# Performance work log

Measured on AMD Instinct MI355X. Metric: run time of the kernel, lower is better.

## Reference

```python
"""Hybrid parallel-head-group backbone block for a latent diffusion / flow-matching generator.

Each layer: adaLN modulation -> RMSNorm -> one combined input projection whose columns feed three head groups
(multi-head latent attention with 2-D axial rotary key, 2-D neighbourhood attention with relative position bias,
Fourier token mixing) -> concatenation -> one output projection -> gated residual; then adaLN -> RMSNorm -> gated
MLP with centred depthwise convolution -> gated residual. Context tokens are an un-noised prefix processed by the
same weights (modulated by c_ctx), reading only context tokens; latent tokens read latent + context tokens.

Inputs: x (BATCH, SEQ, D_MODEL), c (BATCH, D_MODEL), ctx (BATCH, CTX_LEN, D_MODEL), c_ctx (D_MODEL,),
per-layer weights stacked on a leading DEPTH axis, g_final (D_MODEL,).
Output: latent stream (BATCH, SEQ, D_MODEL).
"""
import jax, jax.numpy as jnp
from jax import lax
import numpy as np

D_MODEL = 2048
BATCH = 4
SEQ = 4096
DEPTH = 2

GRID_W = 64
CTX_LEN = 256
EPS = 1e-6

MLA_HEADS = 8
MLA_NOPE = 128
MLA_ROPE = 64
MLA_V = 128
MLA_Q_RANK = 512
MLA_KV_RANK = 512
MLA_SCALE = (MLA_NOPE + MLA_ROPE) ** -0.5
ROPE_BASE = 10000.0

NA_HEADS = 4
NA_HEAD_DIM = 128
NA_KH = 8
NA_KW = 16
NA_SCALE = NA_HEAD_DIM ** -0.5

FN_GROUPS = 4
FN_CH = 128

MLA_WIDTH = MLA_HEADS * MLA_V
NA_WIDTH = NA_HEADS * NA_HEAD_DIM
FN_WIDTH = FN_GROUPS * FN_CH
MIX_WIDTH = MLA_WIDTH + NA_WIDTH + FN_WIDTH
IN_SPLITS = (MLA_Q_RANK, MLA_KV_RANK, MLA_ROPE, NA_WIDTH, NA_WIDTH, NA_WIDTH, FN_WIDTH)
IN_COLS = sum(IN_SPLITS)

D_FF = 5632
CONV_W = 3
Q_BLOCK = 128


def rmsnorm(x, g):
    xf = x.astype(jnp.float32)
    y = xf * lax.rsqrt(jnp.mean(xf * xf, axis=-1, keepdims=True) + EPS)
    return (y * g.astype(jnp.float32)).astype(x.dtype)


def split_columns(u):
    offs = np.cumsum(IN_SPLITS)[:-1].tolist()
    return jnp.split(u, offs, axis=-1)


def axial_angles(rows, cols):
    n = MLA_ROPE // 4
    freqs = ROPE_BASE ** (-jnp.arange(n, dtype=jnp.float32) / n)
    ang_r = rows.astype(jnp.float32)[:, None, None] * freqs
    ang_c = cols.astype(jnp.float32)[:, None, None] * freqs
    return ang_r, ang_c


def rotate(x, ang):
    n = x.shape[-1] // 2
    x1, x2 = x[..., :n], x[..., n:]
    cos, sin = jnp.cos(ang).astype(x.dtype), jnp.sin(ang).astype(x.dtype)
    return jnp.concatenate([x1 * cos - x2 * sin, x2 * cos + x1 * sin], axis=-1)


def axial_rope(x, ang_r, ang_c):
    h = x.shape[-1] // 2
    return jnp.concatenate([rotate(x[..., :h], ang_r), rotate(x[..., h:], ang_c)], axis=-1)


def mla_qkv(c_q, c_kv, k_r, g_q, w_uq, g_kv, w_ukv, angles):
    B, L, _ = c_q.shape
    q = (rmsnorm(c_q, g_q) @ w_uq).reshape(B, L, MLA_HEADS, MLA_NOPE + MLA_ROPE)
    kv = (rmsnorm(c_kv, g_kv) @ w_ukv).reshape(B, L, MLA_HEADS, MLA_NOPE + MLA_V)
    q_nope, q_rope = q[..., :MLA_NOPE], q[..., MLA_NOPE:]
    k_nope, v = kv[..., :MLA_NOPE], kv[..., MLA_NOPE:]
    k_rope = k_r[:, :, None, :]
    if angles is not None:
        q_rope = axial_rope(q_rope, *angles)
        k_rope = axial_rope(k_rope, *angles)
    q = jnp.concatenate([q_nope, q_rope], axis=-1)
    k = jnp.concatenate([k_nope, jnp.broadcast_to(k_rope, (B, L, MLA_HEADS, MLA_ROPE))], axis=-1)
    return q, k, v


def blocked_attention(q, k, v, scale):
    B, L, H, dq = q.shape
    dv = v.shape[-1]
    nb = L // Q_BLOCK
    qb = q.reshape(B, nb, Q_BLOCK, H, dq).transpose(1, 0, 2, 3, 4)

    def one_block(qi):
        s = jnp.einsum('bqhd,bkhd->bhqk', qi, k, preferred_element_type=jnp.float32) * scale
        p = jax.nn.softmax(s, axis=-1).astype(v.dtype)
        return jnp.einsum('bhqk,bkhd->bqhd', p, v)

    o = lax.map(one_block, qb)
    return o.transpose(1, 0, 2, 3, 4).reshape(B, L, H * dv)


def neighborhood_attention(q, k, v, k_ctx, v_ctx, rpb):
    B, S, H, d = q.shape
    rows = S // GRID_W
    kh = min(NA_KH, rows)
    qg = q.reshape(B, rows, GRID_W, H, d)
    kg = k.reshape(B, rows, GRID_W, H, d)
    vg = v.reshape(B, rows, GRID_W, H, d)
    w_idx = jnp.arange(GRID_W)
    col_start = jnp.clip(w_idx - NA_KW // 2, 0, GRID_W - NA_KW)
    col_idx = col_start[:, None] + jnp.arange(NA_KW)
    rel_col = col_idx - w_idx[:, None] + (NA_KW - 1)
    nwin = kh * NA_KW

    def one_row(r):
        rs = jnp.clip(r - kh // 2, 0, rows - kh)
        q_r = lax.dynamic_index_in_dim(qg, r, axis=1, keepdims=False)
        k_rows = lax.dynamic_slice_in_dim(kg, rs, kh, axis=1)
        v_rows = lax.dynamic_slice_in_dim(vg, rs, kh, axis=1)
        k_win = k_rows[:, :, col_idx]
        v_win = v_rows[:, :, col_idx]
        rel_row = rs + jnp.arange(kh) - r + (NA_KH - 1)
        bias = rpb[:, rel_row[None, :, None], rel_col[:, None, :]]
        s_win = jnp.einsum('bwhd,bawjhd->bhwaj', q_r, k_win, preferred_element_type=jnp.float32) * NA_SCALE
        s_win = s_win + bias.astype(jnp.float32)
        s_ctx = jnp.einsum('bwhd,bchd->bhwc', q_r, k_ctx, preferred_element_type=jnp.float32) * NA_SCALE
        s = jnp.concatenate([s_win.reshape(B, H, GRID_W, nwin), s_ctx], axis=-1)
        p = jax.nn.softmax(s, axis=-1).astype(v.dtype)
        p_win = p[..., :nwin].reshape(B, H, GRID_W, kh, NA_KW)
        p_ctx = p[..., nwin:]
        return (jnp.einsum('bhwaj,bawjhd->bwhd', p_win, v_win)
                + jnp.einsum('bhwc,bchd->bwhd', p_ctx, v_ctx))

    o = lax.map(one_row, jnp.arange(rows))
    return o.transpose(1, 0, 2, 3, 4).reshape(B, S, H * d)


def fourier_mix(f, w_fnet):
    B, L, _ = f.shape
    fg = f.reshape(B, L, FN_GROUPS, FN_CH).astype(jnp.float32)
    spec = jnp.fft.fft2(fg, axes=(1, 3), norm='ortho').real.astype(f.dtype)
    return jnp.einsum('blgc,gcd->blgd', spec, w_fnet).reshape(B, L, FN_WIDTH)


def conv_ffn(h, w_up, conv_w, conv_b, w_down):
    L = h.shape[1]
    u = h @ w_up
    up = jnp.pad(u, ((0, 0), (CONV_W // 2, CONV_W // 2), (0, 0)))
    u = sum(up[:, j:j + L] * conv_w[j] for j in range(CONV_W)) + conv_b
    gate, val = jnp.split(u, 2, axis=-1)
    return (jax.nn.silu(gate) * val) @ w_down


def heads(t, n_heads):
    B, L, _ = t.shape
    return t.reshape(B, L, n_heads, -1)


def setup_inputs(seed: int = 0) -> dict:
    key = jax.random.key(seed)
    ks = jax.random.split(key, 24)
    D = D_MODEL

    def nrm(k, shape, scale):
        return jax.random.normal(k, shape, jnp.float32) * scale

    return {
        'x': nrm(ks[0], (BATCH, SEQ, D), 1.0),
        'c': nrm(ks[1], (BATCH, D), 1.0),
        'ctx': nrm(ks[2], (BATCH, CTX_LEN, D), 1.0),
        'c_ctx': nrm(ks[3], (D,), 1.0),
        'w_mod': nrm(ks[4], (DEPTH, D, 6 * D), D ** -0.5),
        'b_mod': nrm(ks[5], (DEPTH, 6 * D), 0.02),
        'g_attn': 1.0 + nrm(ks[6], (DEPTH, D), 0.02),
        'g_ffn': 1.0 + nrm(ks[7], (DEPTH, D), 0.02),
        'w_in': nrm(ks[8], (DEPTH, D, IN_COLS), D ** -0.5),
        'g_q': 1.0 + nrm(ks[9], (DEPTH, MLA_Q_RANK), 0.02),
        'w_uq': nrm(ks[10], (DEPTH, MLA_Q_RANK, MLA_HEADS * (MLA_NOPE + MLA_ROPE)), MLA_Q_RANK ** -0.5),
        'g_kv': 1.0 + nrm(ks[11], (DEPTH, MLA_KV_RANK), 0.02),
        'w_ukv': nrm(ks[12], (DEPTH, MLA_KV_RANK, MLA_HEADS * (MLA_NOPE + MLA_V)), MLA_KV_RANK ** -0.5),
        'na_rpb': nrm(ks[13], (DEPTH, NA_HEADS, 2 * NA_KH - 1, 2 * NA_KW - 1), 0.1),
        'w_fnet': nrm(ks[14], (DEPTH, FN_GROUPS, FN_CH, FN_CH), FN_CH ** -0.5),
        'w_out': nrm(ks[15], (DEPTH, MIX_WIDTH, D), MIX_WIDTH ** -0.5),
        'w_up': nrm(ks[16], (DEPTH, D, 2 * D_FF), D ** -0.5),
        'conv_w': nrm(ks[17], (DEPTH, CONV_W, 2 * D_FF), CONV_W ** -0.5),
        'conv_b': nrm(ks[18], (DEPTH, 2 * D_FF), 0.02),
        'w_down': nrm(ks[19], (DEPTH, D_FF, D), D_FF ** -0.5),
        'g_final': 1.0 + nrm(ks[20], (D,), 0.02),
    }


def reference(x, c, ctx, c_ctx, w_mod, b_mod, g_attn, g_ffn, w_in, g_q, w_uq, g_kv, w_ukv,
              na_rpb, w_fnet, w_out, w_up, conv_w, conv_b, w_down, g_final):
    S = x.shape[1]
    pos = jnp.arange(S)
    angles = axial_angles(pos // GRID_W, pos % GRID_W)
    xc = ctx
    mod_in = jax.nn.silu(c)
    modc_in = jax.nn.silu(c_ctx)

    for l in range(DEPTH):
        ctx_out = l < DEPTH - 1
        sh1, sc1, gt1, sh2, sc2, gt2 = jnp.split((mod_in @ w_mod[l] + b_mod[l])[:, None, :], 6, axis=-1)
        csh1, csc1, cgt1, csh2, csc2, cgt2 = jnp.split(modc_in @ w_mod[l] + b_mod[l], 6, axis=-1)

        h = rmsnorm(x, g_attn[l]) * (1 + sc1) + sh1
        hc = rmsnorm(xc, g_attn[l]) * (1 + csc1) + csh1
        cq, ckv, kr, qn, kn, vn, f = split_columns(h @ w_in[l])
        cq_c, ckv_c, kr_c, qn_c, kn_c, vn_c, f_c = split_columns(hc @ w_in[l])

        q_m, k_m, v_m = mla_qkv(cq, ckv, kr, g_q[l], w_uq[l], g_kv[l], w_ukv[l], angles)
        q_mc, k_mc, v_mc = mla_qkv(cq_c, ckv_c, kr_c, g_q[l], w_uq[l], g_kv[l], w_ukv[l], None)
        o_mla = blocked_attention(q_m, jnp.concatenate([k_m, k_mc], axis=1),
                                  jnp.concatenate([v_m, v_mc], axis=1), MLA_SCALE)
        kn_c, vn_c = heads(kn_c, NA_HEADS), heads(vn_c, NA_HEADS)
        o_na = neighborhood_attention(heads(qn, NA_HEADS), heads(kn, NA_HEADS), heads(vn, NA_HEADS),
                                      kn_c, vn_c, na_rpb[l])
        o_fn = fourier_mix(f, w_fnet[l])
        x = x + gt1 * (jnp.concatenate([o_mla, o_na, o_fn], axis=-1) @ w_out[l])

        if ctx_out:
            o_mla_c = blocked_attention(q_mc, k_mc, v_mc, MLA_SCALE)
            o_na_c = blocked_attention(heads(qn_c, NA_HEADS), kn_c, vn_c, NA_SCALE)
            o_fn_c = fourier_mix(f_c, w_fnet[l])
            xc = xc + cgt1 * (jnp.concatenate([o_mla_c, o_na_c, o_fn_c], axis=-1) @ w_out[l])

        h2 = rmsnorm(x, g_ffn[l]) * (1 + sc2) + sh2
        x = x + gt2 * conv_ffn(h2, w_up[l], conv_w[l], conv_b[l], w_down[l])
        if ctx_out:
            h2c = rmsnorm(xc, g_ffn[l]) * (1 + csc2) + csh2
            xc = xc + cgt2 * conv_ffn(h2c, w_up[l], conv_w[l], conv_b[l], w_down[l])

    return rmsnorm(x, g_final)
```

## Files before the change

### kernel.hip

```cpp
#include <hip/hip_runtime.h>
#include <hip/hip_cooperative_groups.h>
#include <cstdio>
namespace cg = cooperative_groups;

#define LAS __attribute__((address_space(3)))
#define GAS __attribute__((address_space(1)))
template <class T> __device__ __forceinline__ T* as_global(T* p) { return p; }
#define DI __device__ __forceinline__
typedef unsigned short bf16_t;
typedef short bf16x8 __attribute__((ext_vector_type(8)));
typedef short s16x4 __attribute__((ext_vector_type(4)));
typedef float f32x4 __attribute__((ext_vector_type(4)));
typedef float f32x2 __attribute__((ext_vector_type(2)));
typedef float f32x16 __attribute__((ext_vector_type(16)));
typedef unsigned u32x4 __attribute__((ext_vector_type(4)));
typedef unsigned u32x2 __attribute__((ext_vector_type(2)));
typedef __bf16 bfv2 __attribute__((ext_vector_type(2)));

constexpr int D = 2048, NB = 4, SEQ = 4096, CTXL = 256, ML = NB * SEQ, MC = NB * CTXL, MT = ML + MC;
constexpr int INC = 3136, UC = 3328;
constexpr int U_CQ = 0, U_CKV = 512, U_QN = 1024, U_KN = 1536, U_VN = 2048, U_F = 2560, U_KR = 3072;
constexpr int DFF = 5632, KEYS = SEQ + CTXL;
constexpr float EPS = 1e-6f, LOG2E = 1.4426950408889634f;
constexpr int NT = 512;
constexpr int LDS_BYTES = 136 * 1024;

constexpr size_t al(size_t x) { return (x + 255) & ~(size_t)255; }
constexpr size_t WS_WIN = 0;
constexpr size_t WS_WUQ = WS_WIN + al((size_t)2 * UC * D * 2);
constexpr size_t WS_WUKV = WS_WUQ + al((size_t)2 * 1536 * 512 * 2);
constexpr size_t WS_WOUT = WS_WUKV + al((size_t)2 * 4096 * 512 * 2);
constexpr size_t WS_WUP = WS_WOUT + al((size_t)2 * D * D * 2);
constexpr size_t WS_WDN = WS_WUP + al((size_t)2 * 2 * DFF * D * 2);
constexpr size_t WS_WC = WS_WDN + al((size_t)2 * D * DFF * 2);
constexpr size_t WS_DFTC = WS_WC + al((size_t)2 * 1024 * 512 * 2);
constexpr size_t WS_TRIG = WS_DFTC + al((size_t)256 * 512 * 2);
constexpr size_t WS_ROPE = WS_TRIG + al(4096 * 8);
constexpr size_t WS_MOD = WS_ROPE + al(64 * 16 * 8);
constexpr size_t WS_CTR = WS_MOD + al((size_t)2 * 5 * 12288 * 4);
constexpr size_t WS_X = WS_CTR + 256;
constexpr size_t WS_H = WS_X + al((size_t)MT * D * 4);
constexpr size_t H_ROWS = 1 + MT + 256;
constexpr size_t WS_CAT = WS_H + al(H_ROWS * D * 2);
constexpr size_t WS_YTC = WS_CAT + al((size_t)MT * D * 2);
constexpr size_t WS_U = WS_YTC + al((size_t)2048 * 512 * 2);
constexpr size_t WS_SSQ = WS_U + al((size_t)MT * UC * 2);
constexpr size_t WS_Q = WS_SSQ + al((size_t)MT * 16 * 4);
constexpr size_t WS_KN = WS_Q + al((size_t)MT * 1536 * 2);
constexpr size_t WS_VT = WS_KN + al((size_t)MT * 1024 * 2);
constexpr size_t WS_VNT = WS_VT + al((size_t)32 * 128 * KEYS * 2);
constexpr size_t WS_YT = WS_VNT + al((size_t)16 * 128 * KEYS * 2);
constexpr size_t WS_END = WS_YT + al((size_t)2048 * 8192 * 2);
constexpr size_t WS_ACT = WS_U;
static_assert(WS_ACT + (size_t)MT * DFF * 2 <= WS_END, "ACT alias");
static_assert((size_t)4096 * 8192 * 2 <= H_ROWS * D * 2, "DFT alias");
static_assert(WS_END <= (size_t)805306368, "workspace");

struct Params { const float* in[21]; float* out; unsigned char* ws; };

DI unsigned pk2(float a, float b) { f32x2 v = {a, b}; bfv2 r = __builtin_convertvector(v, bfv2); return __builtin_bit_cast(unsigned, r); }
DI bf16_t f2bf(float a) { return (bf16_t)(pk2(a, 0.f) & 0xffffu); }
DI float shx(float v, int m, int lane) { return __builtin_bit_cast(float, __builtin_amdgcn_ds_bpermute((lane ^ m) << 2, __builtin_bit_cast(int, v))); }
DI float sq4(f32x4 v) { return (v[0] * v[0] + v[1] * v[1]) + (v[2] * v[2] + v[3] * v[3]); }
DI u32x4 pk8(f32x4 a, f32x4 b) { u32x4 w; w.x = pk2(a[0], a[1]); w.y = pk2(a[2], a[3]); w.z = pk2(b[0], b[1]); w.w = pk2(b[2], b[3]); return w; }

namespace pg8 {
constexpr int BM = 256, BK = 64, HALF = 128, HTB = HALF * BK * 2, STAGE_BYTES = 8 * HTB;
DI int lds_byte(int r, int c) { const int st = (r >> 4) * 2 + (c >> 5), rr = r & 15, cc = c & 31, ob = rr * 64 + cc * 2; return st * 1024 + (ob ^ (((ob >> 9) & 1) << 5)); }
DI void stage_rc(int b, int& R, int& C) { const int st = b / 1024, sb = b % 1024, swz = sb ^ (((sb >> 9) & 1) << 5); R = (st >> 1) * 16 + swz / 64; C = (st & 1) * 32 + (swz % 64) / 2; }
DI int perm32(int rho) { const int n = rho >> 4, i = rho & 15; return 8 * (i >> 2) + 4 * n + (i & 3); }
struct Unit { int pm, pn; };
struct Gemm { const bf16_t* A; const bf16_t* Bt; int lda, ldb, K; int conv; };

struct Sched {
    int nM, nN, cnt, G, c, i0, start;
    DI void init(int nM_, int nN_, int G_, int c_, int start_) { nM = nM_; nN = nN_; cnt = nM * nN; G = G_; c = c_; start = start_;
        i0 = (start_ > c_) ? (start_ - c_ + G_ - 1) / G_ : 0; }
    DI bool next(int i, Unit& u) const {
        const long L = (long)(i0 + i) * G + c - start; if (L >= cnt) return false;
        const int w = (int)L, nig = 8 * nN, gid = w / nig, fm = gid * 8, gsz = (nM - fm) < 8 ? (nM - fm) : 8;
        u.pm = fm + ((w % nig) % gsz); u.pn = (w % nig) / gsz; return true;
    }
};
struct OneUnit { Unit u; bool has; DI bool next(int i, Unit& o) const { o = u; return has && i == 0; } };

template <class Epi, class SchedT>
DI void gemm_phase(LAS unsigned char* lds, const Gemm g, const SchedT& S, const Epi& E) {
    int tid = threadIdx.x; asm volatile("" : "+v"(tid));
// ... 63 lines not shown
            PG8_BAR; PG8_WAIT_L(0); PG8_MMA(0, 1, At, B1); PG8_BAR;
            PG8_LDA(At, 1, 1); PG8_STAGE(PG8_SA(1, 0), a3, voffA);
            PG8_BAR; PG8_WAIT_L(0); PG8_MMA(1, 0, At, B0); PG8_BAR; PG8_SCHED;
            PG8_STAGE(PG8_SB(1, 1), b3 + hstepB, voffB);
            PG8_WAIT_V(6); PG8_BAR; PG8_MMA(1, 1, At, B1); PG8_BAR;
        }
        { int fr2 = fr, fq2 = fq, wr2 = wr, wc2 = wc; asm volatile("" : "+v"(fr2), "+v"(fq2), "+s"(wr2), "+s"(wc2));
          E(acc, cur, wr2, wc2, fr2, fq2); }
        if (has_next) mk_voff();
        if (!has_next) break;
#pragma unroll
        for (int a = 0; a < 2; ++a)
#pragma unroll
            for (int b = 0; b < 2; ++b)
#pragma unroll
                for (int m = 0; m < 4; ++m)
#pragma unroll
                    for (int n = 0; n < 2; ++n) acc[a][b][m][n] = (f32x4){0.f, 0.f, 0.f, 0.f};
        cur = nxt; cA = nA; cB = nB; ++ui;
    }
    PG8_WAIT_V(0);
    if (wr == 0) PG8_BAR;
    PG8_BAR;
#undef PG8_SA
#undef PG8_SB
#undef PG8_STAGE
#undef PG8_LDA
#undef PG8_LDB
#undef PG8_MMA
#undef PG8_WAIT_V
#undef PG8_WAIT_L
#undef PG8_BAR
#undef PG8_SCHED
}
}
using pg8::Unit;
typedef const f32x4 (&AccRef)[2][2][4][2];

DI void row_bk(int row, int& b, int& key) { if (row < ML) { b = row >> 12; key = row & 4095; } else { const int rc = row - ML; b = rc >> 8; key = SEQ + (rc & 255); } }
DI void rope8(f32x4& v0, f32x4& v1, int row, int axis, int fq, int lane, const f32x2* rope) {
    const int l = row & 4095, pos = axis ? (l & 63) : (l >> 6);
    const f32x2* t = rope + pos * 16 + 8 * (fq & 1);
    const float sgn = (fq < 2) ? -1.f : 1.f;
#pragma unroll
    for (int j = 0; j < 4; ++j) {
        const float p0 = shx(v0[j], 32, lane), p1 = shx(v1[j], 32, lane);
        const f32x2 c0 = t[j], c1 = t[4 + j];
        v0[j] = v0[j] * c0.x + sgn * p0 * c0.y; v1[j] = v1[j] * c1.x + sgn * p1 * c1.y;
    }
}

struct EpiU {
    static constexpr bool PERM = true;
    bf16_t* U; float* ssq; bf16_t* VnT; const f32x2* rope; float qscale;
    DI void operator()(AccRef acc, const Unit& u, int wr, int wc, int fr, int fq) const {
        const int pn = u.pn, rowb = u.pm * 256 + wr * 64 + fr;
        if (pn == 8 || pn == 9) {
#pragma unroll
            for (int ai = 0; ai < 2; ++ai)
#pragma unroll
                for (int m = 0; m < 4; ++m) { int b, key; row_bk(rowb + ai * 128 + m * 16, b, key);
#pragma unroll
                    for (int bj = 0; bj < 2; ++bj) { const int hn = 2 * (pn - 8) + bj;
#pragma unroll
                        for (int n = 0; n < 2; ++n) { bf16_t* dst = VnT + ((size_t)((b * 4 + hn) * 128 + 32 * wc + 8 * fq + 4 * n)) * KEYS + key;
#pragma unroll
                            for (int j = 0; j < 4; ++j) dst[(size_t)j * KEYS] = f2bf(acc[ai][bj][m][n][j]); } } }
            return;
        }
        const float sc = (pn == 4 || pn == 5) ? qscale : 1.f;
#pragma unroll
        for (int ai = 0; ai < 2; ++ai)
#pragma unroll
            for (int m = 0; m < 4; ++m) { const int row = rowb + ai * 128 + m * 16; float ss = 0.f;
#pragma unroll
                for (int bj = 0; bj < 2; ++bj) { f32x4 v0 = acc[ai][bj][m][0] * sc, v1 = acc[ai][bj][m][1] * sc;
                    if (pn == 12 && bj == 0 && wc < 2 && row < ML) rope8(v0, v1, row, wc & 1, fq, fq * 16 + fr, rope);
                    ss += sq4(v0) + sq4(v1);
                    *(u32x4*)(U + (size_t)row * UC + 256 * pn + 128 * bj + 32 * wc + 8 * fq) = pk8(v0, v1); }
                if (pn < 4) { ss += shx(ss, 16, fq * 16 + fr); ss += shx(ss, 32, fq * 16 + fr); if (fq == 0) ssq[(size_t)row * 16 + pn * 4 + wc] = ss; } }
    }
};
DI float row_rstd(const float* ssq, int row, int which) { const f32x4 a = *(const f32x4*)(ssq + (size_t)row * 16 + which * 8), b = *(const f32x4*)(ssq + (size_t)row * 16 + which * 8 + 4);
    const float s = ((a[0] + a[1]) + (a[2] + a[3])) + ((b[0] + b[1]) + (b[2] + b[3])); return __builtin_amdgcn_rsqf(s * (1.f / 512.f) + EPS); }
struct EpiQ {
    static constexpr bool PERM = true;
    bf16_t* Q; const float* ssq; const f32x2* rope; float scale;
    DI void operator()(AccRef acc, const Unit& u, int wr, int wc, int fr, int fq) const {
        const int rowb = u.pm * 256 + wr * 64 + fr;
#pragma unroll
        for (int ai = 0; ai < 2; ++ai)
#pragma unroll
            for (int m = 0; m < 4; ++m) { const int row = rowb + ai * 128 + m * 16; const float rs = row_rstd(ssq, row, 0) * scale;
#pragma unroll
                for (int bj = 0; bj < 2; ++bj) { const int c32 = 256 * u.pn + 128 * bj + 32 * wc; f32x4 v0 = acc[ai][bj][m][0] * rs, v1 = acc[ai][bj][m][1] * rs;
                    if (((c32 >> 6) % 3) == 2 && row < ML) rope8(v0, v1, row, (c32 >> 5) & 1, fq, fq * 16 + fr, rope);
                    *(u32x4*)(Q + (size_t)row * 1536 + c32 + 8 * fq) = pk8(v0, v1); } }
    }
};
struct EpiKV {
    static constexpr bool PERM = true;
    bf16_t* KN; bf16_t* VT; const float* ssq;
    DI void operator()(AccRef acc, const Unit& u, int wr, int wc, int fr, int fq) const {
        const int pn = u.pn, rowb = u.pm * 256 + wr * 64 + fr;
#pragma unroll
        for (int ai = 0; ai < 2; ++ai)
#pragma unroll
            for (int m = 0; m < 4; ++m) { const int row = rowb + ai * 128 + m * 16; const float rs = row_rstd(ssq, row, 1); int b, key; row_bk(row, b, key);
#pragma unroll
                for (int bj = 0; bj < 2; ++bj) {
                    if (pn < 4) { *(u32x4*)(KN + (size_t)row * 1024 + 256 * pn + 128 * bj + 32 * wc + 8 * fq) = pk8(acc[ai][bj][m][0] * rs, acc[ai][bj][m][1] * rs); }
                    else { const int h = 2 * (pn - 4) + bj;
#pragma unroll
                        for (int n = 0; n < 2; ++n) { bf16_t* dst = VT + ((size_t)((b * 8 + h) * 128 + 32 * wc + 8 * fq + 4 * n)) * KEYS + key;
#pragma unroll
                            for (int j = 0; j < 4; ++j) dst[(size_t)j * KEYS] = f2bf(acc[ai][bj][m][n][j] * rs); } } } }
    }
};
struct EpiY {
    static constexpr bool PERM = true;
    bf16_t* YT; bf16_t* YTc;
    DI void operator()(AccRef acc, const Unit& u, int wr, int wc, int fr, int fq) const {
        const int g = u.pm;
#pragma unroll
        for (int ai = 0; ai < 2; ++ai)
#pragma unroll
            for (int m = 0; m < 4; ++m) { const int d = 64 * wr + 16 * m + fr;
#pragma unroll
                for (int bj = 0; bj < 2; ++bj) { const int tok = 256 * u.pn + 128 * bj + 32 * wc + 8 * fq; const u32x4 w = pk8(acc[ai][bj][m][0], acc[ai][bj][m][1]);
                    if (tok < ML) { const int b = tok >> 12, l = tok & 4095; *(u32x4*)(YT + ((size_t)((b * 4 + g) * 128 + d)) * 8192 + ai * 4096 + l) = w; }
                    else { const int tc = tok - ML, b = tc >> 8, l = tc & 255; *(u32x4*)(YTc + ((size_t)((b * 4 + g) * 128 + d)) * 512 + ai * 256 + l) = w; } } }
    }
};
struct EpiF {
    static constexpr bool PERM = true;
    bf16_t* CAT; int ctx;
    DI void operator()(AccRef acc, const Unit& u, int wr, int wc, int fr, int fq) const {
        const int b = u.pn >> 1;
#pragma unroll
        for (int ai = 0; ai < 2; ++ai)
#pragma unroll
            for (int m = 0; m < 4; ++m) { const int lp = u.pm * 256 + 128 * ai + 64 * wr + 16 * m + fr; const int row = ctx ? (ML + b * 256 + lp) : (b * 4096 + lp);
#pragma unroll
                for (int bj = 0; bj < 2; ++bj) { const int g = 2 * (u.pn & 1) + bj;
                    *(u32x4*)(CAT + (size_t)row * D + 1536 + g * 128 + 32 * wc + 8 * fq) = pk8(acc[ai][bj][m][0], acc[ai][bj][m][1]); } }
    }
};
struct EpiRes {
    static constexpr bool PERM = false;
    const float* xl; const float* xc; float* out; const float* gate;
    DI void operator()(AccRef acc, const Unit& u, int wr, int wc, int fr, int fq) const {
        const int row0 = u.pm * 256; const int midx = row0 < ML ? (row0 >> 12) : 4;
        const float* src = row0 < ML ? xl : (xc - (size_t)ML * D);
        const float* gp = gate + (size_t)midx * 12288;
        const int col0 = u.pn * 256 + wc * 32 + 4 * fq;
        f32x4 gv[2][2];
#pragma unroll
        for (int bj = 0; bj < 2; ++bj)
#pragma unroll
            for (int n = 0; n < 2; ++n) gv[bj][n] = *(const f32x4*)(gp + col0 + bj * 128 + n * 16);
#pragma unroll
        for (int ai = 0; ai < 2; ++ai)
#pragma unroll
            for (int m = 0; m < 4; ++m) { const size_t off = (size_t)(row0 + wr * 64 + fr + ai * 128 + m * 16) * D + col0;
#pragma unroll
                for (int bj = 0; bj < 2; ++bj)
#pragma unroll
                    for (int n = 0; n < 2; ++n) { const f32x4 xv = *(const f32x4*)(src + off + bj * 128 + n * 16);
                        *(f32x4*)(out + off + bj * 128 + n * 16) = xv + gv[bj][n] * acc[ai][bj][m][n]; }
                asm volatile("" ::: "memory"); }
    }
};
DI float dpp_ror1(float v) { return __builtin_bit_cast(float, __builtin_amdgcn_update_dpp(0, __builtin_bit_cast(int, v), 0x121, 0xf, 0xf, false)); }
DI float dpp_ror15(float v) { return __builtin_bit_cast(float, __builtin_amdgcn_update_dpp(0, __builtin_bit_cast(int, v), 0x12f, 0xf, 0xf, false)); }
struct EpiConv {
    static constexpr bool PERM = true;
    bf16_t* ACT; const float* cw; const float* cb; int Mq;
    DI void operator()(AccRef acc, const Unit& u, int wr, int wc, int fr, int fq) const {
#pragma unroll
        for (int n = 0; n < 2; ++n) {
            const int cg_ = 128 * u.pn + 32 * wc + 8 * fq + 4 * n;
#pragma unroll
            for (int ai = 0; ai < 2; ++ai) {
                const int tok0 = 248 * u.pm - 1 + 62 * (2 * ai + wr);
                f32x4 o[4];
// ... 21 lines not shown
                    }
                }
#pragma unroll
                for (int m = 0; m < 4; ++m) { const int li = 16 * m + fr, tok = tok0 + li;
                    if (li >= 1 && li <= 62 && tok < Mq) { u32x2 v; v.x = pk2(o[m][0], o[m][1]); v.y = pk2(o[m][2], o[m][3]);
                        *(u32x2*)(ACT + (size_t)tok * DFF + cg_) = v; } }
            }
        }
    }
};

struct Frame {
    LAS unsigned char* lds; unsigned char* ldsg; int tid, lane, wave, G, vcu;
    const Params& P; unsigned char* ws;
    DI const float* inp(int i) const { return as_global(P.in[i]); }
    DI float* outp() const { return as_global(P.out); }
    DI int nrep(int d) const { int n = 1 + d; asm volatile("" : "+s"(n)); return n; }
    DI void refresh() { int t = threadIdx.x; asm volatile("" : "+v"(t)); tid = t; lane = t & 63; wave = __builtin_amdgcn_readfirstlane(t >> 6);
        long z = 0; asm volatile("" : "+s"(z)); ws = P.ws + z;
        int g = gridDim.x, bx = blockIdx.x; asm volatile("" : "+s"(g), "+s"(bx)); G = g; vcu = (g % 8 == 0) ? (bx % 8) * (g / 8) + bx / 8 : bx; }
};

DI void p_mod(const Frame& F) {
    LAS float* sv = (LAS float*)F.lds; LAS float* red = sv + 5 * 2048;
    const float* c = F.inp(1); const float* cc = F.inp(3);
    for (int i = F.tid; i < 5 * 2048; i += NT) { const int r = i >> 11, k = i & 2047; const float v = r < 4 ? c[r * 2048 + k] : cc[k]; sv[i] = v / (1.f + __expf(-v)); }
    __syncthreads();
    float* mod = (float*)(F.ws + WS_MOD);
    for (int tile = F.vcu; tile < 768; tile += F.G) {
        const int l = tile / 384, colb = (tile % 384) * 32, cl = F.tid & 31, kg = F.tid >> 5;
        const float* w = F.inp(4) + (size_t)l * 2048 * 12288 + colb + cl;
        float a0 = 0.f, a1 = 0.f, a2 = 0.f, a3 = 0.f, a4 = 0.f;
#pragma unroll 16
        for (int k = kg * 128; k < kg * 128 + 128; ++k) { const float wv = __builtin_nontemporal_load(w + (size_t)k * 12288); a0 += sv[k] * wv; a1 += sv[2048 + k] * wv; a2 += sv[4096 + k] * wv; a3 += sv[6144 + k] * wv; a4 += sv[8192 + k] * wv; }
        LAS float* rp = red + (kg * 32 + cl) * 5; rp[0] = a0; rp[1] = a1; rp[2] = a2; rp[3] = a3; rp[4] = a4;
        __syncthreads();
        if (F.tid < 160) { const int r = F.tid >> 5; float s = 0.f;
#pragma unroll
            for (int q = 0; q < 16; ++q) s += red[(q * 32 + cl) * 5 + r];
            mod[(size_t)(l * 5 + r) * 12288 + colb + cl] = s + F.inp(5)[l * 12288 + colb + cl]; }
        __syncthreads();
    }
}
DI void p_tables(const Frame& F) {
    const int gt = F.vcu * NT + F.tid, gn = F.G * NT;
    LAS f32x2* t4096 = (LAS f32x2*)F.lds;
    __syncthreads();
    for (int i = F.tid; i < 4096; i += NT) { f32x2 v; v.x = cospif((float)i / 2048.f); v.y = sinpif((float)i / 2048.f); t4096[i] = v; }
    __syncthreads();
    f32x2* rope = (f32x2*)(F.ws + WS_ROPE);
    for (int i = gt; i < 1024; i += gn) { const int pos = i >> 4, k = i & 15; const float fr = powf(10000.f, -(float)k / 16.f); const float a = (float)pos * fr; f32x2 v; v.x = cosf(a); v.y = sinf(a); rope[i] = v; }
    if (gt < 32) ((unsigned*)(F.ws + WS_CTR))[gt] = 0u;
    if (F.tid == 0) *(float**)(F.ws + WS_CTR + 128) = F.outp();
    bf16_t* dc = (bf16_t*)F.outp() + (size_t)4096 * 8192;
    for (int i = gt; i < 256 * 512; i += gn) { const int lp = i >> 9, cc = i & 511, part = cc >> 8, l = cc & 255; const f32x2 t = t4096[((lp * l) & 255) * 16];
        dc[i] = f2bf((part ? -t.y : t.x) * (1.f / 16.f)); }
    bf16_t* wc = (bf16_t*)(F.ws + WS_WC); const float* wf = F.inp(14);
    for (int i = gt; i < 2 * 4 * 2 * 128 * 128; i += gn) {
        const int d = i & 127, cch = (i >> 7) & 127, part = (i >> 14) & 1, g = (i >> 15) & 3, l = i >> 17;
        const float* wp = wf + ((size_t)(l * 4 + g) * 128) * 128 + d; float sacc = 0.f;
        for (int c2 = 0; c2 < 128; ++c2) { const f32x2 t = t4096[((cch * c2) & 127) * 32]; sacc += (part ? t.y : t.x) * wp[(size_t)c2 * 128]; }
        sacc *= 0.08838834764831845f;
        bf16_t* row = wc + ((size_t)l * 1024 + (g * 2 + part) * 128 + d) * 512;
#pragma unroll
        for (int g2 = 0; g2 < 4; ++g2) row[g2 * 128 + cch] = (g2 == g) ? f2bf(sacc) : (bf16_t)0;
    }
    bf16_t* dft = (bf16_t*)F.outp();
    for (int ch = gt; ch < 4096 * 1024; ch += gn) { const int lp = ch >> 10, c8 = ch & 1023, part = c8 >> 9, l0 = (c8 & 511) * 8; f32x4 a, b;
#pragma unroll
        for (int j = 0; j < 4; ++j) { const f32x2 t0 = t4096[(lp * (l0 + j)) & 4095], t1 = t4096[(lp * (l0 + 4 + j)) & 4095];
            a[j] = (part ? -t0.y : t0.x) * (1.f / 64.f); b[j] = (part ? -t1.y : t1.x) * (1.f / 64.f); }
        *(u32x4*)(dft + (size_t)lp * 8192 + part * 4096 + l0) = pk8(a, b); }
    __syncthreads();
}
struct CvDesc { const float* src; const float* kscale; bf16_t* dst; int K, Nsrc, Ndst, mapid, ntiles; };
DI int cv_map(int mapid, int n) {
    if (mapid == 1) return n < 1024 ? n : (n < 3072 ? n + 64 : (n < 3136 ? n - 2048 : -1));
    if (mapid == 2) { const int which = n >> 10, h = (n >> 7) & 7, j = n & 127; return h * 256 + which * 128 + j; }
    if (mapid == 3) { const int pn = n >> 8, bj = (n >> 7) & 1, q = n & 127; return bj * DFF + pn * 128 + q; }
    return n;
}
DI CvDesc cv_desc(const Frame& F, int m) {
    const int l = m / 6, j = m % 6; CvDesc d; d.kscale = nullptr; d.mapid = 0;
    if (j == 0) { d.src = F.inp(8) + (size_t)l * D * INC; d.K = D; d.Nsrc = INC; d.dst = (bf16_t*)(F.ws + WS_WIN) + (size_t)l * UC * D; d.Ndst = UC; d.mapid = 1; }
    else if (j == 1) { d.src = F.inp(10) + (size_t)l * 512 * 1536; d.K = 512; d.Nsrc = 1536; d.dst = (bf16_t*)(F.ws + WS_WUQ) + (size_t)l * 1536 * 512; d.Ndst = 1536; d.kscale = F.inp(9) + l * 512; }
    else if (j == 2) { d.src = F.inp(12) + (size_t)l * 512 * 2048; d.K = 512; d.Nsrc = 2048; d.dst = (bf16_t*)(F.ws + WS_WUKV) + (size_t)l * 2048 * 512; d.Ndst = 2048; d.kscale = F.inp(11) + l * 512; d.mapid = 2; }
    else if (j == 3) { d.src = F.inp(15) + (size_t)l * D * D; d.K = D; d.Nsrc = D; d.dst = (bf16_t*)(F.ws + WS_WOUT) + (size_t)l * D * D; d.Ndst = D; }
    else if (j == 4) { d.src = F.inp(16) + (size_t)l * D * 2 * DFF; d.K = D; d.Nsrc = 2 * DFF; d.dst = (bf16_t*)(F.ws + WS_WUP) + (size_t)l * 2 * DFF * D; d.Ndst = 2 * DFF; d.mapid = 3; }
    else { d.src = F.inp(19) + (size_t)l * DFF * D; d.K = DFF; d.Nsrc = D; d.dst = (bf16_t*)(F.ws + WS_WDN) + (size_t)l * D * DFF; d.Ndst = D; }
    d.ntiles = (d.Ndst / 128) * (d.K / 64); return d;
}
struct CvTile { const float* src; const float* kscale; bf16_t* dst; int K, Nsrc, sc0, sc1, n0, k0; bool ok; };
DI CvTile cv_tile(const Frame& F, int t) {
    CvTile r; r.ok = false;
    for (int m = 0; m < 12; ++m) { const CvDesc d = cv_desc(F, m);
        if (t < d.ntiles) { const int ntn = d.Ndst / 128; r.n0 = (t % ntn) * 128; r.k0 = (t / ntn) * 64; r.src = d.src; r.kscale = d.kscale; r.dst = d.dst; r.K = d.K; r.Nsrc = d.Nsrc;
            r.sc0 = cv_map(d.mapid, r.n0); r.sc1 = cv_map(d.mapid, r.n0 + 64); r.ok = true; return r; }
        t -= d.ntiles; }
    return r;
}
DI void cv_load(const Frame& F, const CvTile& t, f32x4 (&r)[4]) {
#pragma unroll
    for (int h = 0; h < 2; ++h) { const int sc = h ? t.sc1 : t.sc0;
#pragma unroll
        for (int p = 0; p < 2; ++p) { const int kk = p * 32 + (F.tid >> 4);
            f32x4 v = {0.f, 0.f, 0.f, 0.f};
            if (sc >= 0) { v = __builtin_nontemporal_load((const f32x4*)(t.src + (size_t)(t.k0 + kk) * t.Nsrc + sc + (F.tid & 15) * 4)); if (t.kscale) v *= t.kscale[t.k0 + kk]; }
            r[h * 2 + p] = v; } }
}
DI void p_convert(const Frame& F) {
    LAS float* ts = (LAS float*)F.lds;
    int t = F.vcu; CvTile cur = cv_tile(F, t); f32x4 r[4]; int buf = 0;
    if (cur.ok) cv_load(F, cur, r);
    while (cur.ok) {
        LAS float* tb = ts + buf * (2 * 64 * 65);
#pragma unroll
        for (int h = 0; h < 2; ++h)
#pragma unroll
            for (int p = 0; p < 2; ++p) { const int kk = p * 32 + (F.tid >> 4); LAS float* q = tb + h * (64 * 65) + kk * 65 + (F.tid & 15) * 4;
                q[0] = r[h * 2 + p][0]; q[1] = r[h * 2 + p][1]; q[2] = r[h * 2 + p][2]; q[3] = r[h * 2 + p][3]; }
        __syncthreads();
        const CvTile nxt = cv_tile(F, t + F.G);
        if (nxt.ok) cv_load(F, nxt, r);
#pragma unroll
        for (int h = 0; h < 2; ++h) { const int n = F.tid >> 3, kc = F.tid & 7; const LAS float* q = tb + h * (64 * 65) + n; f32x4 a, b;
// ... 191 lines not shown
        if (idx < 512 || (idx >= 768 && idx < 800)) {
            int b, h, row0;
            if (idx < 512) { b = idx >> 7; h = (idx >> 4) & 7; row0 = b * 4096 + (idx & 15) * 256; it.t0 = 0; it.ntl = 64; }
            else { const int j = idx - 768; b = j >> 3; h = j & 7; row0 = ML + b * 256; it.t0 = 0; it.ntl = 0; }
            it.q = Q + (size_t)row0 * 1536 + h * 192; it.ldq = 1536;
            it.kn = KN + h * 128; it.ldk = 1024; it.kr = U + U_KR;
            it.vt = VT + (size_t)(b * 8 + h) * 128 * KEYS;
            it.o = CAT + (size_t)row0 * D + h * 128; it.ldo = D;
            it.lat_row0 = b * 4096; it.ctx_row0 = ML + b * 256;
            attn_item<192>(F, it, rpb);
        } else {
            int b, hn, row0;
            if (idx < 768) { const int j = idx - 512; b = j >> 6; hn = (j >> 4) & 3; const int R = j & 15; row0 = b * 4096 + R * 256;
                const int rlo = max(4 * R - 4, 0), rhi = min(max(4 * R - 1, 0), 56) + 7; it.t0 = rlo; it.ntl = rhi - rlo + 1; it.mode = 1; it.r0 = 4 * R; it.hn = hn; }
            else { const int j = idx - 800; b = j >> 2; hn = j & 3; row0 = ML + b * 256; it.t0 = 0; it.ntl = 0; }
            it.q = U + (size_t)row0 * UC + U_QN + hn * 128; it.ldq = UC;
            it.kn = U + U_KN + hn * 128; it.ldk = UC;
            it.vt = VNT + (size_t)(b * 4 + hn) * 128 * KEYS;
            it.o = CAT + (size_t)row0 * D + 1024 + hn * 128; it.ldo = D;
            it.lat_row0 = b * 4096; it.ctx_row0 = ML + b * 256;
            attn_item<128>(F, it, rpb);
        }
    }
}

#ifndef PHMASK
#define PHMASK 0x7ff
#endif
#define PH(k) (((PHMASK) >> (k)) & 1)
#ifndef DUPMASK
#define DUPMASK 0x000
#endif
#define REP(k) for (int rep_ = 0, nrep_ = F.nrep((DUPMASK >> (k)) & 1); rep_ < nrep_; ++rep_)
#define Hbuf ((bf16_t*)(F.ws + WS_H))
#define H (Hbuf + D)
#define X ((float*)(F.ws + WS_X))
#define U ((bf16_t*)(F.ws + WS_U))
#define SSQ ((float*)(F.ws + WS_SSQ))
#define CAT ((bf16_t*)(F.ws + WS_CAT))
#define mod ((const float*)(F.ws + WS_MOD))
#define rope ((const f32x2*)(F.ws + WS_ROPE))
#define GSYNC() do { grid.sync(); F.refresh(); } while (0)
DI void layer_body(Frame& F, cg::grid_group& grid, const int l) {
        const int Mq = l == 0 ? MT : ML;
#define modl (mod + (size_t)l * 5 * 12288)
#define xl (l == 0 ? F.inp(0) : (const float*)X)
#define xc (l == 0 ? F.inp(2) : (const float*)(X + (size_t)ML * D))
        REP(1) {
        if (PH(1)) norm_phase(F, xl, xc, MT, F.inp(6) + l * D, modl, 0, 2048, H, nullptr);
        GSYNC(); }
        REP(2) {
        { pg8::Gemm g{H, (const bf16_t*)(F.ws + WS_WIN) + (size_t)l * UC * D, D, D, D, 0};
          pg8::Sched S; S.init(MT / 256, UC / 256, F.G, F.vcu, 0);
          EpiU E{U, SSQ, (bf16_t*)(F.ws + WS_VNT), rope, 0.08838834764831845f * LOG2E};
          if (PH(2)) pg8::gemm_phase(F.lds, g, S, E); }
        GSYNC(); }
        REP(3) {
        { int start = 0;
          { pg8::Gemm g{U + U_CQ, (const bf16_t*)(F.ws + WS_WUQ) + (size_t)l * 1536 * 512, UC, 512, 512, 0};
            pg8::Sched S; S.init(Mq / 256, 6, F.G, F.vcu, start); start += (Mq / 256) * 6;
            EpiQ E{(bf16_t*)(F.ws + WS_Q), SSQ, rope, 0.07216878364870323f * LOG2E};
            if (PH(3)) pg8::gemm_phase(F.lds, g, S, E); }
          { pg8::Gemm g{U + U_CKV, (const bf16_t*)(F.ws + WS_WUKV) + (size_t)l * 2048 * 512, UC, 512, 512, 0};
            pg8::Sched S; S.init(MT / 256, 8, F.G, F.vcu, start); start += (MT / 256) * 8;
            EpiKV E{(bf16_t*)(F.ws + WS_KN), (bf16_t*)(F.ws + WS_VT), SSQ};
            if (PH(4)) pg8::gemm_phase(F.lds, g, S, E); }
          { pg8::Gemm g{(const bf16_t*)(F.ws + WS_WC) + (size_t)l * 1024 * 512, U + U_F, 512, UC, 512, 0};
            pg8::Sched S; S.init(4, Mq / 256, F.G, F.vcu, start);
            EpiY E{(bf16_t*)(F.ws + WS_YT), (bf16_t*)(F.ws + WS_YTC)};
            if (PH(5)) pg8::gemm_phase(F.lds, g, S, E); } }
        GSYNC(); }
        REP(7) {
        if (F.vcu < 128 || (l == 0 && F.vcu < 136)) {
            const bool cx = F.vcu >= 128; const int ld = cx ? 512 : 8192;
            long zo = 0; asm volatile("" : "+s"(zo)); const bf16_t* dftp = (const bf16_t*)F.P.out + zo;
            pg8::Gemm g{dftp + (cx ? (size_t)4096 * 8192 : (size_t)0), (const bf16_t*)(F.ws + (cx ? WS_YTC : WS_YT)), ld, ld, ld, 0};
            pg8::OneUnit S; S.u.pm = cx ? 0 : (F.vcu & 15); S.u.pn = cx ? (F.vcu - 128) : (F.vcu >> 4); S.has = true;
            EpiF E{CAT, cx ? 1 : 0}; if (PH(6)) pg8::gemm_phase(F.lds, g, S, E); }
        if (PH(7)) mixer_attention(F, l, l + 2 * rep_);
        GSYNC(); }
        REP(8) {
        { pg8::Gemm g{CAT, (const bf16_t*)(F.ws + WS_WOUT) + (size_t)l * D * D, D, D, D, 0};
          pg8::Sched S; S.init(Mq / 256, 8, F.G, F.vcu, 0);
          EpiRes E{xl, xc, X, modl + 4096};
          if (PH(8)) pg8::gemm_phase(F.lds, g, S, E); }
        GSYNC(); }
        REP(4) {
        if (PH(1)) norm_phase(F, X, X + (size_t)ML * D, Mq, F.inp(7) + l * D, modl, 6144, 8192, H, nullptr);
        GSYNC(); }
        REP(10) {
        { pg8::Gemm g{Hbuf, (const bf16_t*)(F.ws + WS_WUP) + (size_t)l * 2 * DFF * D, D, D, D, 1};
          pg8::Sched S; S.init((Mq + 247) / 248, 44, F.G, F.vcu, 0);
          EpiConv E{(bf16_t*)(F.ws + WS_ACT), F.inp(17) + (size_t)l * 3 * 2 * DFF, F.inp(18) + (size_t)l * 2 * DFF, Mq};
          if (PH(10)) pg8::gemm_phase(F.lds, g, S, E); }
        GSYNC(); }
        { pg8::Gemm g{(const bf16_t*)(F.ws + WS_ACT), (const bf16_t*)(F.ws + WS_WDN) + (size_t)l * D * DFF, DFF, DFF, DFF, 0};
          pg8::Sched S; S.init(Mq / 256, 8, F.G, F.vcu, 0);
          EpiRes E{X, X + (size_t)ML * D, X, modl + 10240};
          if (PH(9)) pg8::gemm_phase(F.lds, g, S, E); }
        GSYNC();

}

__global__ void __launch_bounds__(NT) fwd_megakernel(Params p) {
    extern __shared__ __attribute__((aligned(16))) unsigned char lds_raw[];
    cg::grid_group grid = cg::this_grid();
    const int tid_ = threadIdx.x, G_ = gridDim.x, bx_ = blockIdx.x;
    Frame F{(LAS unsigned char*)lds_raw, lds_raw, tid_, tid_ & 63, __builtin_amdgcn_readfirstlane(tid_ >> 6), G_, (G_ % 8 == 0) ? (bx_ % 8) * (G_ / 8) + bx_ / 8 : bx_, p, p.ws};
    REP(0) { if (PH(0)) { p_mod(F);
    p_tables(F);
    p_convert(F); }
    GSYNC(); }

    for (int l = 0; l < 2; ++l) layer_body(F, grid, l);
    if (PH(1)) norm_phase(F, X, X, ML, F.inp(20), nullptr, 0, 0, nullptr, F.outp());
}
#undef Hbuf
#undef H
#undef X
#undef U
#undef SSQ
#undef CAT
#undef mod
#undef rope
#undef modl
#undef xl
#undef xc


// ... 20 lines not shown
```

Measured before the change: 5.918 ms.

## Exploit real-input DFT conjugate symmetry to halve Fourier mixing inverse transform size

The Fourier mixer's token-axis inverse DFT now uses Hermitian symmetry of the real input. The input projection epilogue writes the Fourier columns plus a mirrored copy into a scratch buffer. The channel-mixing GEMM then produces only about half the spectrum (bins 0..2048), and the final DFT matrix shrinks from 4096x8192 to 4096x4096 with half-weighting at DC and Nyquist. This cuts the FLOPs and bytes of the largest Fourier GEMM, at the cost of a bigger channel-mixing weight (K=1024), a custom schedule, extra mirrored writes, and careful edge handling at bins 0 and 2048.

```diff
diff --git a/kernel.hip b/kernel.hip
--- a/kernel.hip
+++ b/kernel.hip
@@ -21,6 +21,8 @@
 constexpr int INC = 3136, UC = 3328;
 constexpr int U_CQ = 0, U_CKV = 512, U_QN = 1024, U_KN = 1536, U_VN = 2048, U_F = 2560, U_KR = 3072;
 constexpr int DFF = 5632, KEYS = SEQ + CTXL;
+constexpr size_t DO_DFT = 0, DO_DFTC = (size_t)4096 * 4096, DO_FF = DO_DFTC + 256 * 512;
+static_assert((DO_FF + (size_t)(ML + MC) * 1024) * 2 <= (size_t)ML * 2048 * 4, "d_out scratch");
 constexpr float EPS = 1e-6f, LOG2E = 1.4426950408889634f;
 constexpr int NT = 512;
 constexpr int LDS_BYTES = 136 * 1024;
@@ -33,7 +35,7 @@
 constexpr size_t WS_WUP = WS_WOUT + al((size_t)2 * D * D * 2);
 constexpr size_t WS_WDN = WS_WUP + al((size_t)2 * 2 * DFF * D * 2);
 constexpr size_t WS_WC = WS_WDN + al((size_t)2 * D * DFF * 2);
-constexpr size_t WS_DFTC = WS_WC + al((size_t)2 * 1024 * 512 * 2);
+constexpr size_t WS_DFTC = WS_WC + al((size_t)2 * 1024 * 1024 * 2);
 constexpr size_t WS_TRIG = WS_DFTC + al((size_t)256 * 512 * 2);
 constexpr size_t WS_ROPE = WS_TRIG + al(4096 * 8);
 constexpr size_t WS_MOD = WS_ROPE + al(64 * 16 * 8);
@@ -203,9 +205,20 @@
 
 struct EpiU {
     static constexpr bool PERM = true;
-    bf16_t* U; float* ssq; bf16_t* VnT; const f32x2* rope; float qscale;
+    bf16_t* U; float* ssq; bf16_t* VnT; const f32x2* rope; float qscale; bf16_t* FF;
     DI void operator()(AccRef acc, const Unit& u, int wr, int wc, int fr, int fq) const {
         const int pn = u.pn, rowb = u.pm * 256 + wr * 64 + fr;
+        if (pn == 10 || pn == 11) {
+#pragma unroll
+            for (int ai = 0; ai < 2; ++ai)
+#pragma unroll
+                for (int m = 0; m < 4; ++m) { const int row = rowb + ai * 128 + m * 16; const int mrow = (row & ~4095) | ((4096 - (row & 4095)) & 4095);
+#pragma unroll
+                    for (int bj = 0; bj < 2; ++bj) { const int c = 256 * (pn - 10) + 128 * bj + 32 * wc + 8 * fq; const u32x4 w = pk8(acc[ai][bj][m][0], acc[ai][bj][m][1]);
+                        *(u32x4*)(FF + (size_t)row * 1024 + c) = w;
+                        if (row < ML) *(u32x4*)(FF + (size_t)mrow * 1024 + 512 + c) = w; } }
+            return;
+        }
         if (pn == 8 || pn == 9) {
 #pragma unroll
             for (int ai = 0; ai < 2; ++ai)
@@ -270,7 +283,7 @@
 };
 struct EpiY {
     static constexpr bool PERM = true;
-    bf16_t* YT; bf16_t* YTc;
+    bf16_t* YT; bf16_t* YTc; int tok_base;
     DI void operator()(AccRef acc, const Unit& u, int wr, int wc, int fr, int fq) const {
         const int g = u.pm;
 #pragma unroll
@@ -278,10 +291,20 @@
 #pragma unroll
             for (int m = 0; m < 4; ++m) { const int d = 64 * wr + 16 * m + fr;
 #pragma unroll
-                for (int bj = 0; bj < 2; ++bj) { const int tok = 256 * u.pn + 128 * bj + 32 * wc + 8 * fq; const u32x4 w = pk8(acc[ai][bj][m][0], acc[ai][bj][m][1]);
-                    if (tok < ML) { const int b = tok >> 12, l = tok & 4095; *(u32x4*)(YT + ((size_t)((b * 4 + g) * 128 + d)) * 8192 + ai * 4096 + l) = w; }
-                    else { const int tc = tok - ML, b = tc >> 8, l = tc & 255; *(u32x4*)(YTc + ((size_t)((b * 4 + g) * 128 + d)) * 512 + ai * 256 + l) = w; } } }
-    }
+                for (int bj = 0; bj < 2; ++bj) { const int tok = tok_base + 256 * u.pn + 128 * bj + 32 * wc + 8 * fq; const u32x4 w = pk8(acc[ai][bj][m][0], acc[ai][bj][m][1]);
+                    if (tok < ML) { const int b = tok >> 12, l = tok & 4095; bf16_t* rowp = YT + ((size_t)((b * 4 + g) * 128 + d)) * 4096;
+                        if (l < 2048) {
+                            if (ai == 0) *(u32x4*)(rowp + l) = w;
+                            else if (l != 0) *(u32x4*)(rowp + 2048 + l) = w;
+                            else { bf16_t* q = rowp + 2048; q[1] = (bf16_t)(w.x >> 16); q[2] = (bf16_t)w.y; q[3] = (bf16_t)(w.y >> 16); q[4] = (bf16_t)w.z; q[5] = (bf16_t)(w.z >> 16); q[6] = (bf16_t)w.w; q[7] = (bf16_t)(w.w >> 16); }
+                        } else if (l == 2048 && ai == 0) rowp[2048] = (bf16_t)w.x;
+                    } else { const int tc = tok - ML, b = tc >> 8, l = tc & 255; *(u32x4*)(YTc + ((size_t)((b * 4 + g) * 128 + d)) * 512 + ai * 256 + l) = w; } } }
+    }
+};
+struct SchedY {
+    int G, c, i0, start;
+    DI void init(int G_, int c_, int start_) { G = G_; c = c_; start = start_; i0 = (start_ > c_) ? (start_ - c_ + G_ - 1) / G_ : 0; }
+    DI bool next(int i, Unit& u) const { const int L = (i0 + i) * G + c - start; if (L >= 144) return false; const int bt = L >> 2; u.pm = L & 3; u.pn = (bt / 9) * 16 + (bt % 9); return true; }
 };
 struct EpiF {
     static constexpr bool PERM = true;
@@ -409,7 +432,7 @@
     for (int i = gt; i < 1024; i += gn) { const int pos = i >> 4, k = i & 15; const float fr = powf(10000.f, -(float)k / 16.f); const float a = (float)pos * fr; f32x2 v; v.x = cosf(a); v.y = sinf(a); rope[i] = v; }
     if (gt < 32) ((unsigned*)(F.ws + WS_CTR))[gt] = 0u;
     if (F.tid == 0) *(float**)(F.ws + WS_CTR + 128) = F.outp();
-    bf16_t* dc = (bf16_t*)F.outp() + (size_t)4096 * 8192;
+    bf16_t* dc = (bf16_t*)F.outp() + DO_DFTC;
     for (int i = gt; i < 256 * 512; i += gn) { const int lp = i >> 9, cc = i & 511, part = cc >> 8, l = cc & 255; const f32x2 t = t4096[((lp * l) & 255) * 16];
         dc[i] = f2bf((part ? -t.y : t.x) * (1.f / 16.f)); }
     bf16_t* wc = (bf16_t*)(F.ws + WS_WC); const float* wf = F.inp(14);
@@ -418,16 +441,17 @@
         const float* wp = wf + ((size_t)(l * 4 + g) * 128) * 128 + d; float sacc = 0.f;
         for (int c2 = 0; c2 < 128; ++c2) { const f32x2 t = t4096[((cch * c2) & 127) * 32]; sacc += (part ? t.y : t.x) * wp[(size_t)c2 * 128]; }
         sacc *= 0.08838834764831845f;
-        bf16_t* row = wc + ((size_t)l * 1024 + (g * 2 + part) * 128 + d) * 512;
-#pragma unroll
-        for (int g2 = 0; g2 < 4; ++g2) row[g2 * 128 + cch] = (g2 == g) ? f2bf(sacc) : (bf16_t)0;
-    }
-    bf16_t* dft = (bf16_t*)F.outp();
-    for (int ch = gt; ch < 4096 * 1024; ch += gn) { const int lp = ch >> 10, c8 = ch & 1023, part = c8 >> 9, l0 = (c8 & 511) * 8; f32x4 a, b;
-#pragma unroll
-        for (int j = 0; j < 4; ++j) { const f32x2 t0 = t4096[(lp * (l0 + j)) & 4095], t1 = t4096[(lp * (l0 + 4 + j)) & 4095];
-            a[j] = (part ? -t0.y : t0.x) * (1.f / 64.f); b[j] = (part ? -t1.y : t1.x) * (1.f / 64.f); }
-        *(u32x4*)(dft + (size_t)lp * 8192 + part * 4096 + l0) = pk8(a, b); }
+        bf16_t* row = wc + ((size_t)l * 1024 + (g * 2 + part) * 128 + d) * 1024;
+#pragma unroll
+        for (int g2 = 0; g2 < 4; ++g2) { row[g2 * 128 + cch] = (g2 == g) ? f2bf(sacc) : (bf16_t)0; row[512 + g2 * 128 + cch] = (g2 == g) ? f2bf(part ? -sacc : sacc) : (bf16_t)0; }
+    }
+    bf16_t* dft = (bf16_t*)F.outp() + DO_DFT;
+    for (int ch = gt; ch < 4096 * 512; ch += gn) { const int lp = ch >> 9, k0 = (ch & 511) * 8; f32x4 a, b;
+#pragma unroll
+        for (int j = 0; j < 8; ++j) { const int k = k0 + j; const f32x2 t = t4096[(lp * (k & 2047) + (k == 2048 ? lp * 2048 : 0)) & 4095];
+            const float v = (k <= 2048 ? t.x : -t.y) * ((k == 0 || k == 2048) ? (1.f / 128.f) : (1.f / 64.f));
+            if (j < 4) a[j] = v; else b[j - 4] = v; }
+        *(u32x4*)(dft + (size_t)lp * 4096 + k0) = pk8(a, b); }
     __syncthreads();
 }
 struct CvDesc { const float* src; const float* kscale; bf16_t* dst; int K, Nsrc, Ndst, mapid, ntiles; };
@@ -725,7 +749,7 @@
         REP(2) {
         { pg8::Gemm g{H, (const bf16_t*)(F.ws + WS_WIN) + (size_t)l * UC * D, D, D, D, 0};
           pg8::Sched S; S.init(MT / 256, UC / 256, F.G, F.vcu, 0);
-          EpiU E{U, SSQ, (bf16_t*)(F.ws + WS_VNT), rope, 0.08838834764831845f * LOG2E};
+          EpiU E{U, SSQ, (bf16_t*)(F.ws + WS_VNT), rope, 0.08838834764831845f * LOG2E, (bf16_t*)F.outp() + DO_FF};
           if (PH(2)) pg8::gemm_phase(F.lds, g, S, E); }
         GSYNC(); }
         REP(3) {
@@ -738,16 +762,20 @@
             pg8::Sched S; S.init(MT / 256, 8, F.G, F.vcu, start); start += (MT / 256) * 8;
             EpiKV E{(bf16_t*)(F.ws + WS_KN), (bf16_t*)(F.ws + WS_VT), SSQ};
             if (PH(4)) pg8::gemm_phase(F.lds, g, S, E); }
-          { pg8::Gemm g{(const bf16_t*)(F.ws + WS_WC) + (size_t)l * 1024 * 512, U + U_F, 512, UC, 512, 0};
-            pg8::Sched S; S.init(4, Mq / 256, F.G, F.vcu, start);
-            EpiY E{(bf16_t*)(F.ws + WS_YT), (bf16_t*)(F.ws + WS_YTC)};
+          { pg8::Gemm g{(const bf16_t*)(F.ws + WS_WC) + (size_t)l * 1024 * 1024, (const bf16_t*)F.outp() + DO_FF, 1024, 1024, 1024, 0};
+            SchedY S; S.init(F.G, F.vcu, start); start += 144;
+            EpiY E{(bf16_t*)(F.ws + WS_YT), (bf16_t*)(F.ws + WS_YTC), 0};
+            if (PH(5)) pg8::gemm_phase(F.lds, g, S, E); }
+          if (l == 0) { pg8::Gemm g{(const bf16_t*)(F.ws + WS_WC) + (size_t)l * 1024 * 1024, (const bf16_t*)F.outp() + DO_FF + (size_t)ML * 1024, 1024, 1024, 512, 0};
+            pg8::Sched S; S.init(4, MC / 256, F.G, F.vcu, start);
+            EpiY E{(bf16_t*)(F.ws + WS_YT), (bf16_t*)(F.ws + WS_YTC), ML};
             if (PH(5)) pg8::gemm_phase(F.lds, g, S, E); } }
         GSYNC(); }
         REP(7) {
         if (F.vcu < 128 || (l == 0 && F.vcu < 136)) {
-            const bool cx = F.vcu >= 128; const int ld = cx ? 512 : 8192;
+            const bool cx = F.vcu >= 128; const int ld = cx ? 512 : 4096;
             long zo = 0; asm volatile("" : "+s"(zo)); const bf16_t* dftp = (const bf16_t*)F.P.out + zo;
-            pg8::Gemm g{dftp + (cx ? (size_t)4096 * 8192 : (size_t)0), (const bf16_t*)(F.ws + (cx ? WS_YTC : WS_YT)), ld, ld, ld, 0};
+            pg8::Gemm g{dftp + (cx ? DO_DFTC : DO_DFT), (const bf16_t*)(F.ws + (cx ? WS_YTC : WS_YT)), ld, ld, ld, 0};
             pg8::OneUnit S; S.u.pm = cx ? 0 : (F.vcu & 15); S.u.pn = cx ? (F.vcu - 128) : (F.vcu >> 4); S.has = true;
             EpiF E{CAT, cx ? 1 : 0}; if (PH(6)) pg8::gemm_phase(F.lds, g, S, E); }
         if (PH(7)) mixer_attention(F, l, l + 2 * rep_);
```

After: 5.790 ms. 1.02x faster.
